# Optimization experiments

Measured on AMD Instinct MI355X. Metric: run time of the kernel, lower is better.

Reference implementation:

```python
"""Hybrid bidirectional encoder block with parallel head groups (Hymba-style).

Per layer l (DEPTH layers, weights stacked on a leading DEPTH axis):
  x = x + 1/2 * SwiGLU_1(RMSNorm(x))                        (macaron half-step FFN)
  u = RMSNorm(x) @ W_in        columns: [c_q | c_kv | k_rope | hyena v, x1, x2]
  a = MLA(c_q, c_kv, k_rope)   (B, S, 8*64)  bidirectional multi-head latent attention
  h = Hyena-2(v, x1, x2)       (B, S, 512)   bidirectional implicit long convolutions
  x = x + (per-head RMSNorm(concat(a, h)) * g) @ W_out      (16 head groups of 64)
  x = x + 1/2 * SwiGLU_2(RMSNorm(x))                        (macaron half-step FFN)
Output: RMSNorm(x).
Inputs: x (BATCH, SEQ, D_MODEL) float32 plus per-layer weights. Output (BATCH, SEQ, D_MODEL).
"""
import math
import jax, jax.numpy as jnp
from jax import lax

D_MODEL = 1024
BATCH = 8
SEQ = 4096
DEPTH = 1

MIX_WIDTH = D_MODEL
HEAD_GROUP_DIM = 64
MLA_HEADS = 8
MLA_NOPE_DIM = 64
MLA_ROPE_DIM = 32
MLA_V_DIM = HEAD_GROUP_DIM
MLA_Q_RANK = 256
MLA_KV_RANK = 128
ROPE_THETA = 10000.0
Q_BLOCK = 128
HYENA_CHANNELS = MIX_WIDTH - MLA_HEADS * MLA_V_DIM
HYENA_GROUPS = HYENA_CHANNELS // HEAD_GROUP_DIM
HYENA_ORDER = 2
SHORT_CONV = 3
FILTER_BANDS = 16
FILTER_EMB = 2 * FILTER_BANDS + 1
FILTER_HIDDEN = 64
DECAY_TARGET = 1e-2
FAST_DECAY_PCT = 0.3
SLOW_DECAY_PCT = 1.5
MAX_DECAY = math.log(DECAY_TARGET) / FAST_DECAY_PCT
MIN_DECAY = math.log(DECAY_TARGET) / SLOW_DECAY_PCT
N_GROUPS = MLA_HEADS + HYENA_GROUPS
IN_COLS = MLA_Q_RANK + MLA_KV_RANK + MLA_ROPE_DIM + (HYENA_ORDER + 1) * HYENA_CHANNELS
IN_SPLITS = (MLA_Q_RANK, MLA_Q_RANK + MLA_KV_RANK, MLA_Q_RANK + MLA_KV_RANK + MLA_ROPE_DIM)
FFN_HIDDEN = 2816
FFN_RES = 0.5
EPS = 1e-6


def rmsnorm(x, g):
    xf = x.astype(jnp.float32)
    y = xf * lax.rsqrt(jnp.mean(xf * xf, axis=-1, keepdims=True) + EPS)
    return y.astype(x.dtype) * g


def swiglu(x, w_gate, w_up, w_down):
    return (jax.nn.silu(x @ w_gate) * (x @ w_up)) @ w_down


def rope_tables(seq):
    inv = 1.0 / (ROPE_THETA ** (jnp.arange(0, MLA_ROPE_DIM, 2, dtype=jnp.float32) / MLA_ROPE_DIM))
    ang = jnp.arange(seq, dtype=jnp.float32)[:, None] * inv[None, :]
    return jnp.cos(ang), jnp.sin(ang)


def apply_rope(x, cos, sin):
    half = x.shape[-1] // 2
    x1, x2 = x[..., :half], x[..., half:]
    cos = cos.astype(x.dtype)
    sin = sin.astype(x.dtype)
    return jnp.concatenate([x1 * cos - x2 * sin, x1 * sin + x2 * cos], axis=-1)


def mla(c_q, c_kv, k_rope, q_norm_g, w_uq, kv_norm_g, w_ukv):
    """Bidirectional MLA. c_q (B,S,Q_RANK), c_kv (B,S,KV_RANK), k_rope (B,S,ROPE)."""
    B, S, _ = c_q.shape
    q = (rmsnorm(c_q, q_norm_g) @ w_uq).reshape(B, S, MLA_HEADS, MLA_NOPE_DIM + MLA_ROPE_DIM)
    kv = (rmsnorm(c_kv, kv_norm_g) @ w_ukv).reshape(B, S, MLA_HEADS, MLA_NOPE_DIM + MLA_V_DIM)
    q_nope, q_pe = q[..., :MLA_NOPE_DIM], q[..., MLA_NOPE_DIM:]
    k_nope, v = kv[..., :MLA_NOPE_DIM], kv[..., MLA_NOPE_DIM:]
    cos, sin = rope_tables(S)
    q_pe = apply_rope(q_pe, cos[:, None, :], sin[:, None, :])
    k_pe = apply_rope(k_rope, cos, sin)
    scale = (MLA_NOPE_DIM + MLA_ROPE_DIM) ** -0.5
    q = jnp.concatenate([q_nope, q_pe], axis=-1) * scale
    k = jnp.concatenate([k_nope, jnp.broadcast_to(k_pe[:, :, None, :], (B, S, MLA_HEADS, MLA_ROPE_DIM))], axis=-1)
    n_blk = S // Q_BLOCK
    q_blocks = q.reshape(B, n_blk, Q_BLOCK, MLA_HEADS, q.shape[-1]).transpose(1, 0, 2, 3, 4)

    def attend(qb):
        s = jnp.einsum('bqhd,bkhd->bhqk', qb, k).astype(jnp.float32)
        p = jax.nn.softmax(s, axis=-1).astype(v.dtype)
        return jnp.einsum('bhqk,bkhd->bqhd', p, v)

    out = lax.map(attend, q_blocks)
    return out.transpose(1, 0, 2, 3, 4).reshape(B, S, MLA_HEADS * MLA_V_DIM)


def short_conv(u, w, b):
    """Centred depthwise conv of width SHORT_CONV. u (B,S,C), w (SHORT_CONV,C)."""
    S = u.shape[1]
    pad = SHORT_CONV // 2
    up = jnp.pad(u, ((0, 0), (pad, SHORT_CONV - 1 - pad), (0, 0)))
    y = b
    for tap in range(SHORT_CONV):
        y = y + up[:, tap:tap + S] * w[tap]
    return y


def hyena_filters(L, w1, b1, w2, b2, w3, freq):
    """Implicit bidirectional filters; returns rfft of length-2L kernels, (L+1, ORDER, C)."""
    f32 = jnp.float32
    pos = jnp.arange(L, dtype=f32)
    t = pos / max(L - 1, 1)
    bands = jnp.linspace(1e-4, FILTER_BANDS - 1, FILTER_BANDS, dtype=f32)
    ang = (2.0 * math.pi * pos / L)[:, None] * bands[None, :]
    z = jnp.concatenate([t[:, None], jnp.cos(ang), -jnp.sin(ang)], axis=-1)
    fr = freq.astype(f32)
    h = jnp.sin(fr * (z @ w1.astype(f32) + b1.astype(f32)))
    h = jnp.sin(fr * (h @ w2.astype(f32) + b2.astype(f32)))
    h = h @ w3.astype(f32)
    deltas = jnp.abs(jnp.linspace(MIN_DECAY, MAX_DECAY, HYENA_CHANNELS, dtype=f32))
    decay = jnp.exp(-t[:, None] * deltas[None, :])
    h = h.reshape(L, HYENA_ORDER, 2, HYENA_CHANNELS) * decay[:, None, None, :]
    h_fwd, h_bwd = h[:, :, 0], h[:, :, 1]
    k = jnp.concatenate([h_fwd, jnp.zeros((1, HYENA_ORDER, HYENA_CHANNELS), f32), h_bwd[:0:-1]], axis=0)
    k = k / jnp.sum(jnp.abs(k), axis=0, keepdims=True)
    return jnp.fft.rfft(k, axis=0)


def fftconv(u, k_f, d):
    """Bidirectional linear convolution via zero-padded FFT plus skip. u (B,L,C)."""
    L = u.shape[1]
    uf32 = u.astype(jnp.float32)
    u_f = jnp.fft.rfft(uf32, n=2 * L, axis=1)
    y = jnp.fft.irfft(u_f * k_f[None], n=2 * L, axis=1)[:, :L]
    return (y + uf32 * d.astype(jnp.float32)).astype(u.dtype)


def hyena(u, conv_w, conv_b, w1, b1, w2, b2, w3, freq, d_skip):
    """Order-2 Hyena: z1 = v, z2 = x1 * (h1 * z1), y = x2 * (h2 * z2)."""
    L = u.shape[1]
    u = short_conv(u, conv_w, conv_b)
    v, x1, x2 = jnp.split(u, HYENA_ORDER + 1, axis=-1)
    k_f = hyena_filters(L, w1, b1, w2, b2, w3, freq)
    z = fftconv(v, k_f[:, 0], d_skip[0]) * x1
    z = fftconv(z, k_f[:, 1], d_skip[1]) * x2
    return z


def setup_inputs(seed: int = 0) -> dict:
    key = jax.random.key(seed)
    ks = iter(jax.random.split(key, 40))

    def nrm(shape, scale):
        return jax.random.normal(next(ks), shape, jnp.float32) * scale

    def gain(shape):
        return 1.0 + nrm(shape, 0.02)

    L_ = DEPTH
    return {
        'x': nrm((BATCH, SEQ, D_MODEL), 1.0),
        'ffn1_norm_g': gain((L_, D_MODEL)),
        'ffn1_w_gate': nrm((L_, D_MODEL, FFN_HIDDEN), D_MODEL ** -0.5),
        'ffn1_w_up': nrm((L_, D_MODEL, FFN_HIDDEN), D_MODEL ** -0.5),
        'ffn1_w_down': nrm((L_, FFN_HIDDEN, D_MODEL), FFN_HIDDEN ** -0.5),
        'mix_norm_g': gain((L_, D_MODEL)),
        'w_in': nrm((L_, D_MODEL, IN_COLS), D_MODEL ** -0.5),
        'q_norm_g': gain((L_, MLA_Q_RANK)),
        'w_uq': nrm((L_, MLA_Q_RANK, MLA_HEADS * (MLA_NOPE_DIM + MLA_ROPE_DIM)), MLA_Q_RANK ** -0.5),
        'kv_norm_g': gain((L_, MLA_KV_RANK)),
        'w_ukv': nrm((L_, MLA_KV_RANK, MLA_HEADS * (MLA_NOPE_DIM + MLA_V_DIM)), MLA_KV_RANK ** -0.5),
        'hyena_conv_w': nrm((L_, SHORT_CONV, (HYENA_ORDER + 1) * HYENA_CHANNELS), SHORT_CONV ** -0.5),
        'hyena_conv_b': nrm((L_, (HYENA_ORDER + 1) * HYENA_CHANNELS), 0.01),
        'filt_w1': nrm((L_, FILTER_EMB, FILTER_HIDDEN), FILTER_EMB ** -0.5),
        'filt_b1': nrm((L_, FILTER_HIDDEN), 0.01),
        'filt_w2': nrm((L_, FILTER_HIDDEN, FILTER_HIDDEN), FILTER_HIDDEN ** -0.5),
        'filt_b2': nrm((L_, FILTER_HIDDEN), 0.01),
        'filt_w3': nrm((L_, FILTER_HIDDEN, HYENA_ORDER * 2 * HYENA_CHANNELS), FILTER_HIDDEN ** -0.5),
        'filt_freq': gain((L_, FILTER_HIDDEN)),
        'hyena_d': nrm((L_, HYENA_ORDER, HYENA_CHANNELS), 0.1),
        'head_norm_g': gain((L_, MIX_WIDTH)),
        'w_out': nrm((L_, MIX_WIDTH, D_MODEL), MIX_WIDTH ** -0.5),
        'ffn2_norm_g': gain((L_, D_MODEL)),
        'ffn2_w_gate': nrm((L_, D_MODEL, FFN_HIDDEN), D_MODEL ** -0.5),
        'ffn2_w_up': nrm((L_, D_MODEL, FFN_HIDDEN), D_MODEL ** -0.5),
        'ffn2_w_down': nrm((L_, FFN_HIDDEN, D_MODEL), FFN_HIDDEN ** -0.5),
        'final_norm_g': gain((D_MODEL,)),
    }


def reference(x, ffn1_norm_g, ffn1_w_gate, ffn1_w_up, ffn1_w_down, mix_norm_g, w_in,
              q_norm_g, w_uq, kv_norm_g, w_ukv, hyena_conv_w, hyena_conv_b,
              filt_w1, filt_b1, filt_w2, filt_b2, filt_w3, filt_freq, hyena_d,
              head_norm_g, w_out, ffn2_norm_g, ffn2_w_gate, ffn2_w_up, ffn2_w_down,
              final_norm_g):
    B, S, _ = x.shape
    for l in range(DEPTH):
        x = x + FFN_RES * swiglu(rmsnorm(x, ffn1_norm_g[l]), ffn1_w_gate[l], ffn1_w_up[l], ffn1_w_down[l])
        u = rmsnorm(x, mix_norm_g[l]) @ w_in[l]
        c_q, c_kv, k_rope, u_hy = jnp.split(u, IN_SPLITS, axis=-1)
        a = mla(c_q, c_kv, k_rope, q_norm_g[l], w_uq[l], kv_norm_g[l], w_ukv[l])
        h = hyena(u_hy, hyena_conv_w[l], hyena_conv_b[l], filt_w1[l], filt_b1[l],
                  filt_w2[l], filt_b2[l], filt_w3[l], filt_freq[l], hyena_d[l])
        mix = jnp.concatenate([a, h], axis=-1).reshape(B, S, N_GROUPS, HEAD_GROUP_DIM)
        mix = rmsnorm(mix, head_norm_g[l].reshape(N_GROUPS, HEAD_GROUP_DIM)).reshape(B, S, MIX_WIDTH)
        x = x + mix @ w_out[l]
        x = x + FFN_RES * swiglu(rmsnorm(x, ffn2_norm_g[l]), ffn2_w_gate[l], ffn2_w_up[l], ffn2_w_down[l])
    return rmsnorm(x, final_norm_g)
```

## Files before the change

### kernel.hip

```cpp
#include <hip/hip_runtime.h>
#include <hip/hip_cooperative_groups.h>
#include <cstdio>
namespace cg = cooperative_groups;
namespace pg8 {
#define PG8_LAS __attribute__((address_space(3)))
typedef unsigned short bf16_t;
typedef short bf16x8 __attribute__((ext_vector_type(8)));
typedef float f32x4 __attribute__((ext_vector_type(4)));
typedef unsigned u32x4 __attribute__((ext_vector_type(4)));
constexpr int BM = 256, BK = 64, HALF = 128, HTB = HALF * BK * 2  , STAGE_BYTES = 8 * HTB, NXCD = 8, WGM = 8;

__host__ __device__ __forceinline__ int lds_byte(int r, int c) { const int st = (r >> 4) * 2 + (c >> 5), rr = r & 15, cc = c & 31, ob = rr * 64 + cc * 2; return st * 1024 + (ob ^ (((ob >> 9) & 1) << 5)); }
__host__ __device__ __forceinline__ void stage_rc(int b, int& R, int& C) { const int st = b / 1024, sb = b % 1024, swz = sb ^ (((sb >> 9) & 1) << 5); R = (st >> 1) * 16 + swz / 64; C = (st & 1) * 32 + (swz % 64) / 2; }
__host__ __device__ __forceinline__ int perm32(int rho) { const int n = rho >> 4, i = rho & 15; return 8 * (i >> 2) + 4 * n + (i & 3); }

struct Unit { int pm, pn; };
struct Gemm { const bf16_t* A; const bf16_t* Bt; int M, N, K; };

struct StaticOrder {
    int nM, nN, nwg, G, c;
    __host__ __device__ void init(int M, int N, int G_, int c_) { nM = M / BM; nN = N / BM; nwg = nM * nN; G = G_; c = c_; }
    __host__ __device__ bool next(int i, Unit& u) const {
        const long L = (long)i * G + c; if (L >= nwg) return false;
        int wgid = (int)L; { const int q = nwg / NXCD, r = nwg % NXCD, xcd = wgid % NXCD, off = wgid / NXCD; wgid = (xcd < r ? xcd * (q + 1) : r * (q + 1) + (xcd - r) * q) + off; }
// ... 228 lines not shown
        for (int i = 0; i < 32; ++i) { const int kk = 2 * i + (lane >> 5); scr[kk * 33 + (lane & 31)] = src[(size_t)(k0 + kk) * ldsrc + scol0 + (lane & 31)]; }
    } else {
#pragma unroll 8
        for (int i = 0; i < 32; ++i) { const int kk = 2 * i + (lane >> 5); scr[kk * 33 + (lane & 31)] = 0.f; }
    }
    LDS_WAIT();
    const int c = lane & 7;
#pragma unroll
    for (int j = 0; j < 4; ++j) { const int n = (lane >> 3) + 8 * j; const LAS float* s = scr + (8 * c) * 33 + n;
        u32x4 o; o.x = pk2(s[0 * 33], s[1 * 33]); o.y = pk2(s[2 * 33], s[3 * 33]); o.z = pk2(s[4 * 33], s[5 * 33]); o.w = pk2(s[6 * 33], s[7 * 33]);
        *(u32x4*)(dst + (size_t)(drow0 + n) * lddst + k0 + 8 * c) = o; }
    LDS_WAIT();
}

__device__ __forceinline__ void rms_row_bf16(const float* xrow, const float* g, bf16_t* orow, int lane) {
    const f32x4* xr = (const f32x4*)xrow + lane; const f32x4* gr = (const f32x4*)g + lane;
    f32x4 v[4]; float s = 0.f;
#pragma unroll
    for (int j = 0; j < 4; ++j) { v[j] = xr[64 * j]; s += (v[j].x * v[j].x + v[j].y * v[j].y) + (v[j].z * v[j].z + v[j].w * v[j].w); }
    const float rstd = 1.0f / sqrtf(wave_sum(s) * (1.0f / DM) + EPSN);
    u32x2* o8 = (u32x2*)orow + lane;
#pragma unroll
    for (int j = 0; j < 4; ++j) { const f32x4 gv = gr[64 * j]; u32x2 w; w.x = pk2(v[j].x * rstd * gv.x, v[j].y * rstd * gv.y); w.y = pk2(v[j].z * rstd * gv.z, v[j].w * rstd * gv.w); o8[64 * j] = w; }
}

__device__ __forceinline__ void filter_block(const Params& p, LAS unsigned char* lds, int pb, int tid) {
    LAS float* z = (LAS float*)(lds + 131072); LAS float* h1 = z + 528; LAS float* h2 = h1 + 1024;
    const float *w1 = p.in[13], *b1 = p.in[14], *w2 = p.in[15], *b2 = p.in[16], *w3 = p.in[17], *fr = p.in[18];
    float* FILT = (float*)(p.ws + WS_FILT); float* NORM = (float*)(p.ws + WS_CTL);
    for (int idx = tid; idx < 528; idx += 512) { const int pp = idx / 33, e = idx - pp * 33; const float t = (float)(pb * 16 + pp);
        float v;
        if (e == 0) v = t / 4095.0f;
        else { const int j = (e - 1) & 15; const float band = 1e-4f + (float)j * ((15.0f - 1e-4f) / 15.0f); const float ang = (6.283185307179586f * t / 4096.0f) * band; float sn, cs; sincos_rr(ang, sn, cs); v = (e <= 16) ? cs : -sn; }
        z[idx] = v; }
    __syncthreads();
    for (int idx = tid; idx < 1024; idx += 512) { const int pp = idx >> 6, j = idx & 63; float a = b1[j];
#pragma unroll 3
        for (int e = 0; e < 33; ++e) a += z[pp * 33 + e] * w1[e * 64 + j];
        float sn, cs; sincos_rr(fr[j] * a, sn, cs); h1[idx] = sn; }
    __syncthreads();
    for (int idx = tid; idx < 1024; idx += 512) { const int pp = idx >> 6, j = idx & 63; float a = b2[j];
#pragma unroll 4
        for (int i = 0; i < 64; ++i) a += h1[pp * 64 + i] * w2[i * 64 + j];
        float sn, cs; sincos_rr(fr[j] * a, sn, cs); h2[idx] = sn; }
    __syncthreads();
    const float dmin = 3.0701134573253945f, dmax = 15.350567286626973f;
#pragma unroll 1
    for (int m = 0; m < 4; ++m) { const int q = tid + 512 * m;
        float acc[16];
#pragma unroll
        for (int pp = 0; pp < 16; ++pp) acc[pp] = 0.f;
#pragma unroll 2
        for (int i = 0; i < 64; ++i) { const float w = w3[i * 2048 + q];
#pragma unroll
            for (int pp = 0; pp < 16; ++pp) acc[pp] += h2[pp * 64 + i] * w; }
        const int o = q >> 10, dir = (q >> 9) & 1, c = q & 511; const float delta = dmin + (float)c * ((dmax - dmin) / 511.0f);
        float sabs = 0.f;
#pragma unroll
        for (int pp = 0; pp < 16; ++pp) { const int t = pb * 16 + pp; const float v = acc[pp] * __expf(-((float)t / 4095.0f) * delta); acc[pp] = v; if (!(dir == 1 && t == 0)) sabs += fabsf(v); }
        float* dst = FILT + ((size_t)((o * 2 + dir) * 512 + c)) * 4096 + pb * 16;
#pragma unroll
        for (int k = 0; k < 4; ++k) *(f32x4*)(dst + 4 * k) = (f32x4){acc[4 * k], acc[4 * k + 1], acc[4 * k + 2], acc[4 * k + 3]};
        atomicAdd(&NORM[o * 512 + c], sabs); }
    __syncthreads();
}

constexpr int KL_STRIDE = 208, VL_STRIDE = 144, KL_BYTES = 64 * KL_STRIDE, VL_BYTES = 64 * VL_STRIDE, ATT_BUF = KL_BYTES + VL_BYTES;
__device__ __forceinline__ bf16x8 pack8(const f32x16& x, int s) {
    u32x4 p; p.x = pk2(x[8 * s], x[8 * s + 1]); p.y = pk2(x[8 * s + 2], x[8 * s + 3]); p.z = pk2(x[8 * s + 4], x[8 * s + 5]); p.w = pk2(x[8 * s + 6], x[8 * s + 7]);
    return __builtin_bit_cast(bf16x8, p);
}
__device__ __forceinline__ void attn_unit(const Params& p, LAS unsigned char* lds, int unit, int tid, int lane, int wave) {
    const int bh = unit >> 4, qb = unit & 15, b = bh >> 3, h = bh & 7, r = lane & 31, hh = lane >> 5;
    const float* Q = (const float*)(p.ws + WS_Q); const bf16_t* KN = (const bf16_t*)(p.ws + WS_KN); const bf16_t* KPE = (const bf16_t*)(p.ws + WS_KPE); const bf16_t* VT = (const bf16_t*)(p.ws + WS_VT);
    bf16_t* MIXN = (bf16_t*)(p.ws + WS_MIXN);
    const size_t tok0 = (size_t)b * SEQ, qrow = tok0 + qb * 256 + wave * 32 + r;
    bf16x8 qf[6];
    { const float QS = 0.14724352f;
      const float* qp = Q + qrow * 768 + 96 * h + 8 * hh;
#pragma unroll
      for (int ks = 0; ks < 4; ++ks) { const f32x4 a = *(const f32x4*)(qp + 16 * ks), b = *(const f32x4*)(qp + 16 * ks + 4);
          u32x4 w; w.x = pk2(a.x * QS, a.y * QS); w.y = pk2(a.z * QS, a.w * QS); w.z = pk2(b.x * QS, b.y * QS); w.w = pk2(b.z * QS, b.w * QS); qf[ks] = __builtin_bit_cast(bf16x8, w); }
      const f32x2_t* tab = (const f32x2_t*)(p.ws + WS_ROPE) + (size_t)((int)(qrow & 4095)) * 16 + 8 * hh;
      float x1[8], x2[8];
      { const f32x4 a = *(const f32x4*)(qp + 64), b = *(const f32x4*)(qp + 68), c = *(const f32x4*)(qp + 80), d = *(const f32x4*)(qp + 84);
        x1[0] = a.x; x1[1] = a.y; x1[2] = a.z; x1[3] = a.w; x1[4] = b.x; x1[5] = b.y; x1[6] = b.z; x1[7] = b.w;
        x2[0] = c.x; x2[1] = c.y; x2[2] = c.z; x2[3] = c.w; x2[4] = d.x; x2[5] = d.y; x2[6] = d.z; x2[7] = d.w; }
      float y1[8], y2[8];
#pragma unroll
      for (int j = 0; j < 8; ++j) { const f32x2_t cs = tab[j]; y1[j] = (x1[j] * cs.x - x2[j] * cs.y) * QS; y2[j] = (x1[j] * cs.y + x2[j] * cs.x) * QS; }
      u32x4 w; w.x = pk2(y1[0], y1[1]); w.y = pk2(y1[2], y1[3]); w.z = pk2(y1[4], y1[5]); w.w = pk2(y1[6], y1[7]); qf[4] = __builtin_bit_cast(bf16x8, w);
      w.x = pk2(y2[0], y2[1]); w.y = pk2(y2[2], y2[3]); w.z = pk2(y2[4], y2[5]); w.w = pk2(y2[6], y2[7]); qf[5] = __builtin_bit_cast(bf16x8, w); }
    const int kc1 = tid + 512; const bool has1 = tid < 256;
    const int key0 = tid / 12, part0 = tid - key0 * 12, key1 = kc1 / 12, part1 = kc1 - key1 * 12;
    const bf16_t* ks0 = part0 < 8 ? KN + (tok0 + key0) * 512 + 64 * h + 8 * part0 : KPE + (tok0 + key0) * 32 + 8 * (part0 - 8);
    const bf16_t* ks1 = part1 < 8 ? KN + (tok0 + key1) * 512 + 64 * h + 8 * part1 : KPE + (tok0 + key1) * 32 + 8 * (part1 - 8);
    const int kst0 = part0 < 8 ? 64 * 512 : 64 * 32, kst1 = part1 < 8 ? 64 * 512 : 64 * 32;
    const bf16_t* vs = VT + (size_t)(64 * h + (tid >> 3)) * MTOK + tok0 + 8 * (tid & 7);
    const int kd0 = key0 * KL_STRIDE + part0 * 16, kd1 = key1 * KL_STRIDE + part1 * 16, vd = KL_BYTES + (tid >> 3) * VL_STRIDE + (tid & 7) * 16;
    u32x4 rk0, rk1 = (u32x4){0u, 0u, 0u, 0u}, rv;
    rk0 = *(const u32x4*)ks0; if (has1) rk1 = *(const u32x4*)ks1; rv = *(const u32x4*)vs;
    *(LAS u32x4*)(lds + kd0) = rk0; if (has1) *(LAS u32x4*)(lds + kd1) = rk1; *(LAS u32x4*)(lds + vd) = rv;
    __syncthreads();
    f32x16 o0, o1;
#pragma unroll
    for (int i = 0; i < 16; ++i) { o0[i] = 0.f; o1[i] = 0.f; }
    float lsum = 0.f;
    for (int kt = 0; kt < 64; ++kt) {
        const int buf = kt & 1; const bool more = kt + 1 < 64;
        if (more) { rk0 = *(const u32x4*)(ks0 + (size_t)(kt + 1) * kst0); if (has1) rk1 = *(const u32x4*)(ks1 + (size_t)(kt + 1) * kst1); rv = *(const u32x4*)(vs + (kt + 1) * 64); }
        const LAS unsigned char* KLb = lds + buf * ATT_BUF; const LAS unsigned char* VLb = KLb + KL_BYTES;
        f32x16 s0, s1;
#pragma unroll
        for (int i = 0; i < 16; ++i) { s0[i] = 0.f; s1[i] = 0.f; }
#pragma unroll
        for (int ks = 0; ks < 6; ++ks) {
            const bf16x8 ka = *(const LAS bf16x8*)(KLb + r * KL_STRIDE + 32 * ks + 16 * hh);
            const bf16x8 kb = *(const LAS bf16x8*)(KLb + (32 + r) * KL_STRIDE + 32 * ks + 16 * hh);
            s0 = mfma32(ka, qf[ks], s0); s1 = mfma32(kb, qf[ks], s1); }
#pragma unroll
        for (int i = 0; i < 16; ++i) { s0[i] = __builtin_amdgcn_exp2f(s0[i]); s1[i] = __builtin_amdgcn_exp2f(s1[i]); lsum += s0[i] + s1[i]; }
        bf16x8 pf[2][2];
        pf[0][0] = pack8(s0, 0); pf[0][1] = pack8(s0, 1); pf[1][0] = pack8(s1, 0); pf[1][1] = pack8(s1, 1);
#pragma unroll
        for (int sub = 0; sub < 2; ++sub)
#pragma unroll
            for (int s = 0; s < 2; ++s) {
                const LAS unsigned char* vp = VLb + r * VL_STRIDE + (32 * sub + 16 * s + 4 * hh) * 2;
                const u32x2 lo0 = *(const LAS u32x2*)vp, hi0 = *(const LAS u32x2*)(vp + 16);
                const u32x2 lo1 = *(const LAS u32x2*)(vp + 32 * VL_STRIDE), hi1 = *(const LAS u32x2*)(vp + 32 * VL_STRIDE + 16);
                const bf16x8 va0 = __builtin_bit_cast(bf16x8, ((u32x4){lo0.x, lo0.y, hi0.x, hi0.y}));
                const bf16x8 va1 = __builtin_bit_cast(bf16x8, ((u32x4){lo1.x, lo1.y, hi1.x, hi1.y}));
                o0 = mfma32(va0, pf[sub][s], o0); o1 = mfma32(va1, pf[sub][s], o1); }
        if (more) { LAS unsigned char* nb = lds + (buf ^ 1) * ATT_BUF; *(LAS u32x4*)(nb + kd0) = rk0; if (has1) *(LAS u32x4*)(nb + kd1) = rk1; *(LAS u32x4*)(nb + vd) = rv; }
        __syncthreads();
    }
    const float l = lsum + __shfl_xor(lsum, 32); const float inv = 1.0f / l;
    float ss = 0.f;
#pragma unroll
    for (int i = 0; i < 16; ++i) { o0[i] *= inv; o1[i] *= inv; ss += o0[i] * o0[i] + o1[i] * o1[i]; }
    ss += __shfl_xor(ss, 32);
    const float rstd = 1.0f / sqrtf(ss * (1.0f / 64.0f) + EPSN);
    const float* hg = p.in[20] + 64 * h;
#pragma unroll
    for (int g = 0; g < 4; ++g) {
        const int dv0 = 8 * g + 4 * hh, dv1 = 32 + dv0;
        const f32x4 g0 = *(const f32x4*)(hg + dv0), g1 = *(const f32x4*)(hg + dv1);
        u32x2 w0, w1;
        w0.x = pk2(o0[4 * g] * rstd * g0.x, o0[4 * g + 1] * rstd * g0.y); w0.y = pk2(o0[4 * g + 2] * rstd * g0.z, o0[4 * g + 3] * rstd * g0.w);
        w1.x = pk2(o1[4 * g] * rstd * g1.x, o1[4 * g + 1] * rstd * g1.y); w1.y = pk2(o1[4 * g + 2] * rstd * g1.z, o1[4 * g + 3] * rstd * g1.w);
        *(u32x2*)(MIXN + qrow * 1024 + 64 * h + dv0) = w0; *(u32x2*)(MIXN + qrow * 1024 + 64 * h + dv1) = w1; }
}

constexpr int UT_STRIDE = 8192 + 32, UTL_BYTES = 8 * UT_STRIDE, RL_OFF = UTL_BYTES;
typedef short bf16x8_u __attribute__((ext_vector_type(8), aligned(2)));
__device__ __forceinline__ void hy_load_filter(const Params& p, LAS unsigned char* lds, int o, int c, int tid) {
    LAS bf16_t* RL = (LAS bf16_t*)(lds + RL_OFF);
    const float* FILT = (const float*)(p.ws + WS_FILT); const float* NORM = (const float*)(p.ws + WS_CTL);
    const float invn = 1.0f / NORM[o * 512 + c];
    const float* hf = FILT + (size_t)((o * 2 + 0) * 512 + c) * 4096; const float* hb = FILT + (size_t)((o * 2 + 1) * 512 + c) * 4096;
    for (int i = tid; i < 8192; i += 512) { float v = 0.f; if (i <= 4095) v = hf[4095 - i] * invn; else if (i < 8191) v = hb[i - 4095] * invn;
        RL[i] = (bf16_t)(pk2(v, 0.f) & 0xffffu); }
}
__device__ __forceinline__ void hy_conv(LAS unsigned char* lds, f32x16 (&acc)[2][2], int lane, int wave) {
    const LAS bf16_t* RL = (const LAS bf16_t*)(lds + RL_OFF);
    const int r = lane & 31, hh = lane >> 5, bb = r & 7, t1o = r >> 3;
#pragma unroll
    for (int a = 0; a < 2; ++a)
#pragma unroll
        for (int b = 0; b < 2; ++b)
#pragma unroll
            for (int i = 0; i < 16; ++i) acc[a][b][i] = 0.f;
    const LAS unsigned char* ub = lds + bb * UT_STRIDE + 16 * hh;
    for (int q = 0; q < 71; ++q) {
        const int d1 = 8 * wave - 63 + q;
        bf16x8 A[2][4], B[2][4];
        const int e0 = 4095 + 8 * hh - r - 64 * d1;
#pragma unroll
        for (int mt = 0; mt < 2; ++mt)
#pragma unroll
            for (int ks = 0; ks < 4; ++ks) { const bf16x8_u w = *(const LAS bf16x8_u*)(RL + e0 + 16 * ks - 32 * mt); A[mt][ks] = w; }
#pragma unroll
        for (int nt = 0; nt < 2; ++nt) { const int s1 = 8 * wave + 4 * nt + t1o - d1; const bool valid = (unsigned)s1 < 64u; const int s1c = valid ? s1 : 0;
#pragma unroll
            for (int ks = 0; ks < 4; ++ks) { bf16x8 v = *(const LAS bf16x8*)(ub + s1c * 128 + 32 * ks); if (!valid) v = (bf16x8){0, 0, 0, 0, 0, 0, 0, 0}; B[nt][ks] = v; } }
#pragma unroll
        for (int ks = 0; ks < 4; ++ks)
#pragma unroll
            for (int mt = 0; mt < 2; ++mt)
#pragma unroll
                for (int nt = 0; nt < 2; ++nt) acc[mt][nt] = mfma32(A[mt][ks], B[nt][ks], acc[mt][nt]);
    }
}
__device__ __forceinline__ void hy_epi(const Params& p, LAS unsigned char* lds, const f32x16 (&acc)[2][2], int o, int c, int lane, int wave) {
    const int r = lane & 31, hh = lane >> 5, bb = r & 7, t1o = r >> 3;
    const bf16_t* UTg = (const bf16_t*)(p.ws + WS_UT); bf16_t* HYT = (bf16_t*)(p.ws + WS_HYT);
    const int gc = 512 * (o + 1) + c;
    const float* cw = p.in[11]; const float w0 = cw[gc], w1 = cw[1536 + gc], w2 = cw[3072 + gc], cbv = p.in[12][gc], dsk = p.in[19][o * 512 + c];
    const bf16_t* gx = UTg + (size_t)gc * MTOK + bb * SEQ;
#pragma unroll
    for (int mt = 0; mt < 2; ++mt)
#pragma unroll
        for (int nt = 0; nt < 2; ++nt)
#pragma unroll
            for (int g = 0; g < 4; ++g) {
                const int t = 64 * (8 * wave + 4 * nt + t1o) + 32 * mt + 8 * g + 4 * hh;
                const u32x2 xr = *(const u32x2*)(gx + t);
                float xv[6];
                xv[0] = t > 0 ? bf2f(gx[t - 1]) : 0.f; xv[5] = t + 4 < SEQ ? bf2f(gx[t + 4]) : 0.f;
                xv[1] = __uint_as_float(xr.x << 16); xv[2] = __uint_as_float(xr.x & 0xffff0000u); xv[3] = __uint_as_float(xr.y << 16); xv[4] = __uint_as_float(xr.y & 0xffff0000u);
                LAS unsigned char* up = lds + bb * UT_STRIDE + t * 2;
                const u32x2 ur = *(const LAS u32x2*)up;
                float uv[4]; uv[0] = __uint_as_float(ur.x << 16); uv[1] = __uint_as_float(ur.x & 0xffff0000u); uv[2] = __uint_as_float(ur.y << 16); uv[3] = __uint_as_float(ur.y & 0xffff0000u);
                float res[4];
#pragma unroll
                for (int j = 0; j < 4; ++j) { const float gate = cbv + w0 * xv[j] + w1 * xv[j + 1] + w2 * xv[j + 2]; res[j] = (acc[mt][nt][4 * g + j] + uv[j] * dsk) * gate; }
                u32x2 w; w.x = pk2(res[0], res[1]); w.y = pk2(res[2], res[3]);
                if (o == 0) *(LAS u32x2*)up = w; else *(u32x2*)(HYT + (size_t)c * MTOK + bb * SEQ + t) = w;
            }
}
__device__ __forceinline__ void hyena_channel(const Params& p, LAS unsigned char* lds, int c, int tid, int lane, int wave) {
    const bf16_t* UTg = (const bf16_t*)(p.ws + WS_UT);
    { const float* cw = p.in[11]; const float w0 = cw[c], w1 = cw[1536 + c], w2 = cw[3072 + c], cbv = p.in[12][c];
      for (int i = 0; i < 8; ++i) { const int ch = tid + 512 * i, b = ch >> 9, s0 = (ch & 511) * 8;
          const bf16_t* src = UTg + (size_t)c * MTOK + b * SEQ + s0;
          const u32x4 raw = *(const u32x4*)src;
          float f[10];
          f[0] = s0 > 0 ? bf2f(src[-1]) : 0.f; f[9] = s0 + 8 < SEQ ? bf2f(src[8]) : 0.f;
          f[1] = __uint_as_float(raw.x << 16); f[2] = __uint_as_float(raw.x & 0xffff0000u); f[3] = __uint_as_float(raw.y << 16); f[4] = __uint_as_float(raw.y & 0xffff0000u);
          f[5] = __uint_as_float(raw.z << 16); f[6] = __uint_as_float(raw.z & 0xffff0000u); f[7] = __uint_as_float(raw.w << 16); f[8] = __uint_as_float(raw.w & 0xffff0000u);
          float v[8];
#pragma unroll
          for (int j = 0; j < 8; ++j) v[j] = cbv + w0 * f[j] + w1 * f[j + 1] + w2 * f[j + 2];
          u32x4 w; w.x = pk2(v[0], v[1]); w.y = pk2(v[2], v[3]); w.z = pk2(v[4], v[5]); w.w = pk2(v[6], v[7]);
          *(LAS u32x4*)(lds + b * UT_STRIDE + s0 * 2) = w; } }
    hy_load_filter(p, lds, 0, c, tid);
    __syncthreads();
    f32x16 acc[2][2];
    hy_conv(lds, acc, lane, wave);
    __syncthreads();
    hy_epi(p, lds, acc, 0, c, lane, wave);
    hy_load_filter(p, lds, 1, c, tid);
    __syncthreads();
    hy_conv(lds, acc, lane, wave);
    hy_epi(p, lds, acc, 1, c, lane, wave);
    __syncthreads();
}

#define XB_TMO      128
#define XB_XCNT(j)  (256  + 64 * (j))
#define XB_XSUB(j)  (1280 + 64 * (j))
#define XB_XGEN(j)  (2304 + 64 * (j))
#define XB_TOP      3328
#define XB_TOPGEN   3392
#define XCD_BAR_WORDS 3456
#define XB_SPIN_CAP (1u << 18)

__device__ __forceinline__ unsigned xb_ld(unsigned* p)              { return __hip_atomic_load(p, __ATOMIC_RELAXED, __HIP_MEMORY_SCOPE_AGENT); }
__device__ __forceinline__ unsigned xb_add(unsigned* p, unsigned v) { return __hip_atomic_fetch_add(p, v, __ATOMIC_RELAXED, __HIP_MEMORY_SCOPE_AGENT); }
__device__ __forceinline__ unsigned xb_xcc_id() { return (unsigned)__builtin_amdgcn_s_getreg((3 << 11) | 20) & 0xFu; }
#define XB_SPIN(cond, bar) do { unsigned _sp = 0; while (cond) { __builtin_amdgcn_s_sleep(1); \
    if ((++_sp & 255u) == 0u) { if (xb_ld(&(bar)[XB_TMO])) break; if (_sp > XB_SPIN_CAP) { atomicAdd(&(bar)[XB_TMO], 1u); break; } } } } while (0)

struct XcdBarrier {
    unsigned* bar; unsigned x;
    volatile LAS unsigned* st;
};

__device__ __forceinline__ XcdBarrier xcd_barrier_post(unsigned* bar, volatile LAS unsigned* st) {
    XcdBarrier b; b.bar = bar; b.x = xb_xcc_id(); b.st = st;
    if (threadIdx.x == 0) (void)xb_add(&bar[XB_XCNT(b.x)], 1u);
    return b;
}
__device__ __forceinline__ void xcd_barrier_complete(unsigned* bar, unsigned x, unsigned& nloc, unsigned& nx) {
    const unsigned G = gridDim.x * gridDim.y * gridDim.z;
    unsigned sum, cnt, mine, sp = 0u;
    for (;;) {
        sum = 0u; cnt = 0u; mine = 0u;
#pragma unroll
        for (unsigned j = 0; j < 16; ++j) { const unsigned c = xb_ld(&bar[XB_XCNT(j)]); sum += c; cnt += (c > 0u) ? 1u : 0u; mine = (j == x) ? c : mine; }
        if (sum == G) break;
        __builtin_amdgcn_s_sleep(1);
        if ((++sp & 255u) == 0u) { if (xb_ld(&bar[XB_TMO])) break; if (sp > XB_SPIN_CAP) { atomicAdd(&bar[XB_TMO], 1u); break; } }
    }
    nloc = mine > 0u ? mine : 1u; nx = cnt > 0u ? cnt : 1u;
}

__device__ __forceinline__ void xcd_barrier(const XcdBarrier& b) {
    asm volatile("s_waitcnt vmcnt(0)" ::: "memory");
    __syncthreads();
    if (threadIdx.x == 0) {
        unsigned* bar = b.bar;
        __builtin_amdgcn_s_waitcnt(0);
        unsigned nloc = b.st[0], nx = b.st[1];
        if (nloc == 0u) { xcd_barrier_complete(bar, b.x, nloc, nx); b.st[0] = nloc; b.st[1] = nx; }
        const unsigned old = xb_add(&bar[XB_XSUB(b.x)], 1u);
        const unsigned gen = old / nloc;
        if (old + 1u == (gen + 1u) * nloc) {
            __builtin_amdgcn_fence(__ATOMIC_RELEASE, "agent");
            asm volatile("s_waitcnt vmcnt(0)" ::: "memory");
            const unsigned og = xb_add(&bar[XB_TOP], 1u);
            const unsigned tg = og / nx;
            if (og + 1u == (tg + 1u) * nx) xb_add(&bar[XB_TOPGEN], 1u);
            else XB_SPIN(xb_ld(&bar[XB_TOPGEN]) == tg, bar);
            __builtin_amdgcn_fence(__ATOMIC_ACQUIRE, "agent");
            xb_add(&bar[XB_XGEN(b.x)], 1u);
            asm volatile("s_waitcnt vmcnt(0)" ::: "memory");
        } else {
            XB_SPIN(xb_ld(&bar[XB_XGEN(b.x)]) == gen, bar);
            __builtin_amdgcn_fence(__ATOMIC_ACQUIRE, "agent");
            asm volatile("s_waitcnt vmcnt(0)" ::: "memory");
        }
    }
    __syncthreads();
}

__global__ void __launch_bounds__(512) fwd_megakernel(Params p) {
    extern __shared__ __attribute__((aligned(16))) unsigned char lds_raw[];
    LAS unsigned char* lds = (LAS unsigned char*)lds_raw;
    cg::grid_group grid = cg::this_grid();
    const int tid = threadIdx.x, lane = tid & 63, wave = __builtin_amdgcn_readfirstlane(tid >> 6);
    const int G = gridDim.x, bx = blockIdx.x;
    const int vcu = (G % 8 == 0) ? (bx % 8) * (G / 8) + bx / 8 : bx;
    const int gw = vcu * 8 + wave, NGW = G * 8;
    unsigned char* ws = p.ws;
    const int lo = p.ph_lo, hi = p.ph_hi;
    volatile LAS unsigned* bst = (volatile LAS unsigned*)(lds + LDS_BYTES - 64);
    if (tid < 2) bst[tid] = 0u;
    __syncthreads();
    const XcdBarrier xbar = xcd_barrier_post((unsigned*)(ws + WS_BAR), bst);
#ifndef P0SEL
#define P0SEL 15
#endif
#ifndef REPMASK
#define REPMASK 0
#endif
#define NREP(k) ((((REPMASK) >> (k)) & 1) ? 2 : 1)
#ifndef P6SEL
#define P6SEL 7
#endif
#ifndef PHMASK
#define PHMASK 0xffff
#endif
#define IN(k) (((PHMASK >> (k)) & 1) && lo <= (k) && (k) < hi)
#define SEAM(k) do { if (IN(k) && IN((k) + 1)) { if ((k) == 0) grid.sync(); else xcd_barrier(xbar); if ((REPMASK >> 15) & 1) xcd_barrier(xbar); } } while (0)
    bf16_t* XN = (bf16_t*)(ws + WS_XN); bf16_t* HB = (bf16_t*)(ws + WS_H);

    if (IN(0)) {
        LAS float* scr = (LAS float*)(lds + wave * 16384);
        constexpr int I_GU = 16 * 176, I_D = 44 * 32, I_INA = 16 * 16, I_INB = 16 * 48, I_UQ = 4 * 24, I_UK = 4 * 16, I_OUT = 16 * 32;
        constexpr int NITEMS = 2 * (I_GU + I_D) + I_INA + I_INB + I_UQ + 2 * I_UK + I_OUT;
        for (int rep = 0; rep < NREP(0); ++rep) if (P0SEL & 1) for (int it = gw; it < NITEMS; it += NGW) {
            int r = it;
            bool done = false;
#pragma unroll
            for (int f = 0; f < 2; ++f) {
                if (done) break;
                const float* wg = p.in[f ? 23 : 2]; const float* wu = p.in[f ? 24 : 3]; const float* wd = p.in[f ? 25 : 4];
                bf16_t* GU = (bf16_t*)(ws + (f ? WS_W2GU : WS_W1GU)); bf16_t* DD = (bf16_t*)(ws + (f ? WS_W2D : WS_W1D));
                if (r < I_GU) { const int kb = r / 176, nb = r - kb * 176, pn = nb >> 3, rb = nb & 7;
                    tr_item(rb < 4 ? wg : wu, FFH, 128 * pn + 32 * (rb & 3), 64 * kb, true, GU, DM, 32 * nb, scr, lane); done = true; break; }
                r -= I_GU;
                if (r < I_D) { const int kb = r / 32, nb = r - kb * 32; tr_item(wd, DM, 32 * nb, 64 * kb, true, DD, FFH, 32 * nb, scr, lane); done = true; break; }
                r -= I_D;
            }
            if (done) continue;
            if (r < I_INA) { const int kb = r / 16, nb = r - kb * 16; tr_item(p.in[6], 1952, 32 * nb, 64 * kb, nb < 13, (bf16_t*)(ws + WS_WINA), DM, 32 * nb, scr, lane); continue; } r -= I_INA;
            if (r < I_INB) { const int kb = r / 48, nb = r - kb * 48; tr_item(p.in[6], 1952, 416 + 32 * nb, 64 * kb, true, (bf16_t*)(ws + WS_WINB), DM, 32 * nb, scr, lane); continue; } r -= I_INB;
            if (r < I_UQ) { const int kb = r / 24, nb = r - kb * 24; tr_item(p.in[8], 768, 32 * nb, 64 * kb, true, (bf16_t*)(ws + WS_WUQ), 256, 32 * nb, scr, lane); continue; } r -= I_UQ;
            if (r < I_UK) { const int kb = r / 16, nb = r - kb * 16; tr_item(p.in[10], 1024, 128 * (nb >> 1) + 32 * (nb & 1), 64 * kb, kb < 2, (bf16_t*)(ws + WS_WUK), 256, 32 * nb, scr, lane); continue; } r -= I_UK;
            if (r < I_UK) { const int kb = r / 16, nb = r - kb * 16; tr_item(p.in[10], 1024, 128 * (nb >> 1) + 64 + 32 * (nb & 1), 64 * kb, kb < 2, (bf16_t*)(ws + WS_WUV), 256, 32 * nb, scr, lane); continue; } r -= I_UK;
            { const int kb = r / 32, nb = r - kb * 32; tr_item(p.in[21], DM, 32 * nb, 64 * kb, true, (bf16_t*)(ws + WS_WOUT), DM, 32 * nb, scr, lane); }
        }
        if (P0SEL & 2) { f32x2_t* tab = (f32x2_t*)(ws + WS_ROPE);
          for (int idx = gw * 64 + lane; idx < SEQ * 16; idx += NGW * 64) { const int s = idx >> 4, i = idx & 15;
              const float inv = exp2f(-(float)i * 0.8304820237218406f); const float ang = (float)s * inv; float sn, cs; sincos_rr(ang, sn, cs); tab[idx] = (f32x2_t){cs, sn}; } }
        __syncthreads();
        if (P0SEL & 4) for (int pb = bx; pb < 256; pb += G) filter_block(p, lds, pb, tid);
        for (int rep = 0; rep < NREP(13); ++rep) if (P0SEL & 8) for (int m = gw; m < MTOK; m += NGW) rms_row_bf16(p.in[0] + (size_t)m * DM, p.in[1], XN + (size_t)m * DM, lane);
    }
    SEAM(0);
    if (IN(1)) for (int rep = 0; rep < NREP(1); ++rep) { __syncthreads(); pg8::Gemm g{XN, (const bf16_t*)(ws + WS_W1GU), MTOK, 2 * FFH, DM}; pg8::StaticOrder S; S.init(MTOK, 2 * FFH, G, bx);
        pg8::EpiSwiGLU E{HB, FFH}; pg8::gemm_phase<pg8::EpiSwiGLU, pg8::StaticOrder>(lds, g, S, E); }
    SEAM(1);
    if (IN(2)) for (int rep = 0; rep < NREP(2); ++rep) { __syncthreads(); pg8::Gemm g{HB, (const bf16_t*)(ws + WS_W1D), MTOK, DM, FFH}; pg8::StaticOrder S; S.init(MTOK, DM, G, bx);
        pg8::EpiResid E{p.in[0], p.out, DM, 0.5f}; pg8::gemm_phase<pg8::EpiResid, pg8::StaticOrder>(lds, g, S, E); }
    SEAM(2);
    if (IN(3)) for (int rep = 0; rep < NREP(3); ++rep) { for (int m = gw; m < MTOK; m += NGW) rms_row_bf16(p.out + (size_t)m * DM, p.in[5], XN + (size_t)m * DM, lane); }
    SEAM(3);
    if (IN(4)) for (int rep = 0; rep < NREP(4); ++rep) { __syncthreads();
        { pg8::Gemm g{XN, (const bf16_t*)(ws + WS_WINA), MTOK, 512, DM}; pg8::StaticOrder S; S.init(MTOK, 512, G, bx);
          pg8::EpiF32 E{(float*)(ws + WS_UA), 512}; pg8::gemm_phase<pg8::EpiF32, pg8::StaticOrder>(lds, g, S, E); }
        { pg8::Gemm g{(const bf16_t*)(ws + WS_WINB), XN, 1536, MTOK, DM}; pg8::StaticOrder S; S.init(1536, MTOK, G, bx);
          pg8::EpiBf16P E{(bf16_t*)(ws + WS_UT), (size_t)MTOK}; pg8::gemm_phase<pg8::EpiBf16P, pg8::StaticOrder>(lds, g, S, E); } }
    SEAM(4);
    if (IN(5)) for (int rep = 0; rep < NREP(5); ++rep) {
        const float* UA = (const float*)(ws + WS_UA); bf16_t* CQN = (bf16_t*)(ws + WS_CQN); bf16_t* CKVN = (bf16_t*)(ws + WS_CKVN); bf16_t* KPE = (bf16_t*)(ws + WS_KPE);
        const f32x2_t* tab = (const f32x2_t*)(ws + WS_ROPE);
// ... 103 lines not shown
```

Before: 2.724 ms.

## Restructure Hyena conv: aligned dual filter copy, inline-asm LDS reads, staged gates

The Hyena convolution inner loop now reads the filter with aligned ds_read2_b32 from a second copy of the filter shifted by one element, which avoids unaligned 16-byte LDS loads. It also reuses two of the six filter fragments from the previous iteration, and points out-of-range B tiles at a zeroed LDS block instead of masking them. The gating inputs (x1, x2 after the short conv) are staged into LDS with batched, coalesced loads rather than gathered per element in the epilogue. Output goes out through one coalesced copy at the end. In exchange the kernel uses more LDS, adds more barriers, and relies on hand-written waitcnt asm.

Result: faster. 2.321 ms (-14.8%).

```diff
diff --git a/kernel.hip b/kernel.hip
--- a/kernel.hip
+++ b/kernel.hip
@@ -404,18 +404,24 @@
         *(u32x2*)(MIXN + qrow * 1024 + 64 * h + dv0) = w0; *(u32x2*)(MIXN + qrow * 1024 + 64 * h + dv1) = w1; }
 }
 
-constexpr int UT_STRIDE = 8192 + 32, UTL_BYTES = 8 * UT_STRIDE, RL_OFF = UTL_BYTES;
-typedef short bf16x8_u __attribute__((ext_vector_type(8), aligned(2)));
+constexpr int UT_STRIDE = 8192 + 16, UTL_BYTES = 8 * UT_STRIDE, RL_OFF = UTL_BYTES, RL1_OFF = 16384 + 64  , ZR_OFF = RL_OFF + 32768 + 128;
+typedef short bf16x8_a4 __attribute__((ext_vector_type(8), aligned(4)));
 __device__ __forceinline__ void hy_load_filter(const Params& p, LAS unsigned char* lds, int o, int c, int tid) {
     LAS bf16_t* RL = (LAS bf16_t*)(lds + RL_OFF);
     const float* FILT = (const float*)(p.ws + WS_FILT); const float* NORM = (const float*)(p.ws + WS_CTL);
     const float invn = 1.0f / NORM[o * 512 + c];
     const float* hf = FILT + (size_t)((o * 2 + 0) * 512 + c) * 4096; const float* hb = FILT + (size_t)((o * 2 + 1) * 512 + c) * 4096;
-    for (int i = tid; i < 8192; i += 512) { float v = 0.f; if (i <= 4095) v = hf[4095 - i] * invn; else if (i < 8191) v = hb[i - 4095] * invn;
-        RL[i] = (bf16_t)(pk2(v, 0.f) & 0xffffu); }
-}
+    float fv[16];
+#pragma unroll
+    for (int k = 0; k < 16; ++k) { const int i = tid + 512 * k; const int j = i - 4095; fv[k] = (k < 8) ? hf[4095 - i] : hb[j > 4095 ? 4095 : j]; }
+#pragma unroll
+    for (int k = 0; k < 16; ++k) { const int i = tid + 512 * k; const float v = (i < 8191) ? fv[k] * invn : 0.f;
+        const bf16_t hv = (bf16_t)(pk2(v, 0.f) & 0xffffu); RL[i] = hv; if (i > 0) RL[RL1_OFF / 2 + i - 1] = hv; }
+    if (tid == 0) RL[RL1_OFF / 2 + 8191] = 0;
+}
+#define HY_RD2(lo, hi, addr, o0, o1, o2, o3) asm volatile("ds_read2_b32 %0, %2 offset0:" #o0 " offset1:" #o1 "\n\tds_read2_b32 %1, %2 offset0:" #o2 " offset1:" #o3 : "=&v"(lo), "=&v"(hi) : "v"(addr))
+#define HY_RDB(dst, addr, off) asm volatile("ds_read_b128 %0, %1 offset:" #off : "=&v"(dst) : "v"(addr))
 __device__ __forceinline__ void hy_conv(LAS unsigned char* lds, f32x16 (&acc)[2][2], int lane, int wave) {
-    const LAS bf16_t* RL = (const LAS bf16_t*)(lds + RL_OFF);
     const int r = lane & 31, hh = lane >> 5, bb = r & 7, t1o = r >> 3;
 #pragma unroll
     for (int a = 0; a < 2; ++a)
@@ -423,33 +429,58 @@
         for (int b = 0; b < 2; ++b)
 #pragma unroll
             for (int i = 0; i < 16; ++i) acc[a][b][i] = 0.f;
-    const LAS unsigned char* ub = lds + bb * UT_STRIDE + 16 * hh;
+    const unsigned lbase = (unsigned)(size_t)lds;
+    const int e00 = 4095 + 8 * hh - r;
+    const unsigned a_cst = lbase + RL_OFF + ((e00 & 1) ? (RL1_OFF + 2 * (e00 - 1)) : 2 * e00) - 64;
+    const unsigned b_cst = lbase + bb * UT_STRIDE + 16 * hh, z_addr = lbase + ZR_OFF;
+    u32x2 wl[6], wh[6]; u32x4 Bq[2][4];
+    { const unsigned a0 = a_cst - 128 * (8 * wave - 63);
+      asm volatile("" ::: "memory");
+      HY_RD2(wl[4], wh[4], a0, 32, 33, 34, 35); HY_RD2(wl[5], wh[5], a0, 40, 41, 42, 43); }
     for (int q = 0; q < 71; ++q) {
         const int d1 = 8 * wave - 63 + q;
-        bf16x8 A[2][4], B[2][4];
-        const int e0 = 4095 + 8 * hh - r - 64 * d1;
-#pragma unroll
-        for (int mt = 0; mt < 2; ++mt)
-#pragma unroll
-            for (int ks = 0; ks < 4; ++ks) { const bf16x8_u w = *(const LAS bf16x8_u*)(RL + e0 + 16 * ks - 32 * mt); A[mt][ks] = w; }
-#pragma unroll
-        for (int nt = 0; nt < 2; ++nt) { const int s1 = 8 * wave + 4 * nt + t1o - d1; const bool valid = (unsigned)s1 < 64u; const int s1c = valid ? s1 : 0;
-#pragma unroll
-            for (int ks = 0; ks < 4; ++ks) { bf16x8 v = *(const LAS bf16x8*)(ub + s1c * 128 + 32 * ks); if (!valid) v = (bf16x8){0, 0, 0, 0, 0, 0, 0, 0}; B[nt][ks] = v; } }
+        const unsigned aa = a_cst - 128 * d1;
+        HY_RD2(wl[0], wh[0], aa, 0, 1, 2, 3); HY_RD2(wl[1], wh[1], aa, 8, 9, 10, 11); HY_RD2(wl[2], wh[2], aa, 16, 17, 18, 19); HY_RD2(wl[3], wh[3], aa, 24, 25, 26, 27);
+#pragma unroll
+        for (int nt = 0; nt < 2; ++nt) { const int s1 = 8 * wave + 4 * nt + t1o - d1; const unsigned ba = ((unsigned)s1 < 64u) ? b_cst + 128 * s1 : z_addr;
+            HY_RDB(Bq[nt][0], ba, 0); HY_RDB(Bq[nt][1], ba, 32); HY_RDB(Bq[nt][2], ba, 64); HY_RDB(Bq[nt][3], ba, 96); }
+        asm volatile("s_waitcnt lgkmcnt(0)" : "+v"(wl[0]), "+v"(wh[0]), "+v"(wl[1]), "+v"(wh[1]), "+v"(wl[2]), "+v"(wh[2]), "+v"(wl[3]), "+v"(wh[3]), "+v"(wl[4]), "+v"(wh[4]), "+v"(wl[5]), "+v"(wh[5]));
+        asm volatile("" : "+v"(Bq[0][0]), "+v"(Bq[0][1]), "+v"(Bq[0][2]), "+v"(Bq[0][3]), "+v"(Bq[1][0]), "+v"(Bq[1][1]), "+v"(Bq[1][2]), "+v"(Bq[1][3]));
+        bf16x8 W6[6];
+#pragma unroll
+        for (int k = 0; k < 6; ++k) W6[k] = __builtin_bit_cast(bf16x8, ((u32x4){wl[k].x, wl[k].y, wh[k].x, wh[k].y}));
 #pragma unroll
         for (int ks = 0; ks < 4; ++ks)
 #pragma unroll
             for (int mt = 0; mt < 2; ++mt)
 #pragma unroll
-                for (int nt = 0; nt < 2; ++nt) acc[mt][nt] = mfma32(A[mt][ks], B[nt][ks], acc[mt][nt]);
-    }
-}
-__device__ __forceinline__ void hy_epi(const Params& p, LAS unsigned char* lds, const f32x16 (&acc)[2][2], int o, int c, int lane, int wave) {
+                for (int nt = 0; nt < 2; ++nt) acc[mt][nt] = mfma32(W6[ks - 2 * mt + 2], __builtin_bit_cast(bf16x8, Bq[nt][ks]), acc[mt][nt]);
+        wl[4] = wl[0]; wh[4] = wh[0]; wl[5] = wl[1]; wh[5] = wh[1];
+    }
+}
+__device__ __forceinline__ void hy_stage_col(const Params& p, LAS unsigned char* lds, int gc, int tid) {
+    const bf16_t* UTg = (const bf16_t*)(p.ws + WS_UT);
+    const float* cw = p.in[11]; const float w0 = cw[gc], w1 = cw[1536 + gc], w2 = cw[3072 + gc], cbv = p.in[12][gc];
+    u32x4 raw[8]; unsigned pv[8], nx[8];
+#pragma unroll
+    for (int i = 0; i < 8; ++i) { const int ch = tid + 512 * i, b = ch >> 9, s0 = (ch & 511) * 8;
+        const bf16_t* src = UTg + (size_t)gc * MTOK + b * SEQ + s0;
+        raw[i] = *(const u32x4*)src; pv[i] = src[s0 > 0 ? -1 : 0]; nx[i] = src[s0 + 8 < SEQ ? 8 : 7]; }
+#pragma unroll
+    for (int i = 0; i < 8; ++i) { const int ch = tid + 512 * i, b = ch >> 9, s0 = (ch & 511) * 8;
+        float f[10];
+        f[0] = s0 > 0 ? __uint_as_float(pv[i] << 16) : 0.f; f[9] = s0 + 8 < SEQ ? __uint_as_float(nx[i] << 16) : 0.f;
+        f[1] = __uint_as_float(raw[i].x << 16); f[2] = __uint_as_float(raw[i].x & 0xffff0000u); f[3] = __uint_as_float(raw[i].y << 16); f[4] = __uint_as_float(raw[i].y & 0xffff0000u);
+        f[5] = __uint_as_float(raw[i].z << 16); f[6] = __uint_as_float(raw[i].z & 0xffff0000u); f[7] = __uint_as_float(raw[i].w << 16); f[8] = __uint_as_float(raw[i].w & 0xffff0000u);
+        float v[8];
+#pragma unroll
+        for (int j = 0; j < 8; ++j) v[j] = cbv + w0 * f[j] + w1 * f[j + 1] + w2 * f[j + 2];
+        u32x4 w; w.x = pk2(v[0], v[1]); w.y = pk2(v[2], v[3]); w.z = pk2(v[4], v[5]); w.w = pk2(v[6], v[7]);
+        *(LAS u32x4*)(lds + b * UT_STRIDE + s0 * 2) = w; }
+}
+template <int MODE>
+__device__ __forceinline__ void hy_own(LAS unsigned char* lds, f32x16 (&acc)[2][2], float dsk, int lane, int wave) {
     const int r = lane & 31, hh = lane >> 5, bb = r & 7, t1o = r >> 3;
-    const bf16_t* UTg = (const bf16_t*)(p.ws + WS_UT); bf16_t* HYT = (bf16_t*)(p.ws + WS_HYT);
-    const int gc = 512 * (o + 1) + c;
-    const float* cw = p.in[11]; const float w0 = cw[gc], w1 = cw[1536 + gc], w2 = cw[3072 + gc], cbv = p.in[12][gc], dsk = p.in[19][o * 512 + c];
-    const bf16_t* gx = UTg + (size_t)gc * MTOK + bb * SEQ;
 #pragma unroll
     for (int mt = 0; mt < 2; ++mt)
 #pragma unroll
@@ -457,45 +488,46 @@
 #pragma unroll
             for (int g = 0; g < 4; ++g) {
                 const int t = 64 * (8 * wave + 4 * nt + t1o) + 32 * mt + 8 * g + 4 * hh;
-                const u32x2 xr = *(const u32x2*)(gx + t);
-                float xv[6];
-                xv[0] = t > 0 ? bf2f(gx[t - 1]) : 0.f; xv[5] = t + 4 < SEQ ? bf2f(gx[t + 4]) : 0.f;
-                xv[1] = __uint_as_float(xr.x << 16); xv[2] = __uint_as_float(xr.x & 0xffff0000u); xv[3] = __uint_as_float(xr.y << 16); xv[4] = __uint_as_float(xr.y & 0xffff0000u);
                 LAS unsigned char* up = lds + bb * UT_STRIDE + t * 2;
                 const u32x2 ur = *(const LAS u32x2*)up;
                 float uv[4]; uv[0] = __uint_as_float(ur.x << 16); uv[1] = __uint_as_float(ur.x & 0xffff0000u); uv[2] = __uint_as_float(ur.y << 16); uv[3] = __uint_as_float(ur.y & 0xffff0000u);
-                float res[4];
-#pragma unroll
-                for (int j = 0; j < 4; ++j) { const float gate = cbv + w0 * xv[j] + w1 * xv[j + 1] + w2 * xv[j + 2]; res[j] = (acc[mt][nt][4 * g + j] + uv[j] * dsk) * gate; }
-                u32x2 w; w.x = pk2(res[0], res[1]); w.y = pk2(res[2], res[3]);
-                if (o == 0) *(LAS u32x2*)up = w; else *(u32x2*)(HYT + (size_t)c * MTOK + bb * SEQ + t) = w;
+                if (MODE == 0) {
+#pragma unroll
+                    for (int j = 0; j < 4; ++j) acc[mt][nt][4 * g + j] += uv[j] * dsk;
+                } else { u32x2 w; w.x = pk2(acc[mt][nt][4 * g] * uv[0], acc[mt][nt][4 * g + 1] * uv[1]); w.y = pk2(acc[mt][nt][4 * g + 2] * uv[2], acc[mt][nt][4 * g + 3] * uv[3]); *(LAS u32x2*)up = w; }
             }
 }
+__device__ __forceinline__ void hy_copy_out(const Params& p, LAS unsigned char* lds, int c, int tid) {
+    bf16_t* HYT = (bf16_t*)(p.ws + WS_HYT);
+#pragma unroll
+    for (int i = 0; i < 8; ++i) { const int ch = tid + 512 * i, b = ch >> 9, s0 = (ch & 511) * 8;
+        *(u32x4*)(HYT + (size_t)c * MTOK + b * SEQ + s0) = *(const LAS u32x4*)(lds + b * UT_STRIDE + s0 * 2); }
+}
 __device__ __forceinline__ void hyena_channel(const Params& p, LAS unsigned char* lds, int c, int tid, int lane, int wave) {
-    const bf16_t* UTg = (const bf16_t*)(p.ws + WS_UT);
-    { const float* cw = p.in[11]; const float w0 = cw[c], w1 = cw[1536 + c], w2 = cw[3072 + c], cbv = p.in[12][c];
-      for (int i = 0; i < 8; ++i) { const int ch = tid + 512 * i, b = ch >> 9, s0 = (ch & 511) * 8;
-          const bf16_t* src = UTg + (size_t)c * MTOK + b * SEQ + s0;
-          const u32x4 raw = *(const u32x4*)src;
-          float f[10];
-          f[0] = s0 > 0 ? bf2f(src[-1]) : 0.f; f[9] = s0 + 8 < SEQ ? bf2f(src[8]) : 0.f;
-          f[1] = __uint_as_float(raw.x << 16); f[2] = __uint_as_float(raw.x & 0xffff0000u); f[3] = __uint_as_float(raw.y << 16); f[4] = __uint_as_float(raw.y & 0xffff0000u);
-          f[5] = __uint_as_float(raw.z << 16); f[6] = __uint_as_float(raw.z & 0xffff0000u); f[7] = __uint_as_float(raw.w << 16); f[8] = __uint_as_float(raw.w & 0xffff0000u);
-          float v[8];
-#pragma unroll
-          for (int j = 0; j < 8; ++j) v[j] = cbv + w0 * f[j] + w1 * f[j + 1] + w2 * f[j + 2];
-          u32x4 w; w.x = pk2(v[0], v[1]); w.y = pk2(v[2], v[3]); w.z = pk2(v[4], v[5]); w.w = pk2(v[6], v[7]);
-          *(LAS u32x4*)(lds + b * UT_STRIDE + s0 * 2) = w; } }
+    const float d0 = p.in[19][c], d1 = p.in[19][512 + c];
+    hy_stage_col(p, lds, c, tid);
+    if (tid < 32) *(LAS unsigned*)(lds + ZR_OFF + 4 * tid) = 0u;
     hy_load_filter(p, lds, 0, c, tid);
     __syncthreads();
     f32x16 acc[2][2];
     hy_conv(lds, acc, lane, wave);
     __syncthreads();
-    hy_epi(p, lds, acc, 0, c, lane, wave);
+    hy_own<0>(lds, acc, d0, lane, wave);
+    __syncthreads();
+    hy_stage_col(p, lds, 512 + c, tid);
     hy_load_filter(p, lds, 1, c, tid);
     __syncthreads();
+    hy_own<1>(lds, acc, 0.f, lane, wave);
+    __syncthreads();
     hy_conv(lds, acc, lane, wave);
-    hy_epi(p, lds, acc, 1, c, lane, wave);
+    __syncthreads();
+    hy_own<0>(lds, acc, d1, lane, wave);
+    __syncthreads();
+    hy_stage_col(p, lds, 1024 + c, tid);
+    __syncthreads();
+    hy_own<1>(lds, acc, 0.f, lane, wave);
+    __syncthreads();
+    hy_copy_out(p, lds, c, tid);
     __syncthreads();
 }
 
```
